# Performance work log

Hardware: AMD Instinct MI355X
Metric: run time of the kernel (lower is better)

Reference implementation:

```python
import jax, jax.numpy as jnp
from jax import lax

D_MODEL = 1024
BATCH = 2
SEQ = 8192
DEPTH = 4
DEC_BATCH = 128
DEC_SEQ = 1
PAST_LEN = 8192

N_A_LAYERS = DEPTH // 2
N_B_LAYERS = DEPTH - N_A_LAYERS
MIX_WIDTH = D_MODEL
XATTN_HEADS = 4
XATTN_WIDTH = MIX_WIDTH // 4
XATTN_HEAD_DIM = XATTN_WIDTH // XATTN_HEADS
N_MEM = 256
HGRN_WIDTH = MIX_WIDTH - XATTN_WIDTH
HGRN_HEAD_DIM = 128
HGRN_HEADS = HGRN_WIDTH // HGRN_HEAD_DIM
HGRN_CHUNK = 64
SWA_HEAD_DIM = 64
SWA_WIDTH = MIX_WIDTH - XATTN_WIDTH
SWA_HEADS = SWA_WIDTH // SWA_HEAD_DIM
SWA_KV_HEADS = 4
SWA_GROUP = SWA_HEADS // SWA_KV_HEADS
SWA_KV_WIDTH = SWA_KV_HEADS * SWA_HEAD_DIM
WINDOW = 128
ROPE_THETA = 10000.0
D_FF = 4 * D_MODEL
EPS = 1e-6


def rms_norm(x, gain):
    xf = x.astype(jnp.float32)
    y = xf * lax.rsqrt(jnp.mean(xf * xf, axis=-1, keepdims=True) + EPS)
    return (y * gain.astype(jnp.float32)).astype(x.dtype)


def rope(x, pos):
    half = x.shape[-1] // 2
    inv = ROPE_THETA ** (-jnp.arange(half, dtype=jnp.float32) / half)
    ang = pos.astype(jnp.float32)[:, None] * inv[None, :]
    cos = jnp.cos(ang)[None, :, None, :]
    sin = jnp.sin(ang)[None, :, None, :]
    xf = x.astype(jnp.float32)
    x1, x2 = xf[..., :half], xf[..., half:]
    return jnp.concatenate([x1 * cos - x2 * sin, x2 * cos + x1 * sin], axis=-1).astype(x.dtype)


def hgrn2_scan(q, k, v, log_f, s0):
    B, L, H, _ = q.shape
    C = min(HGRN_CHUNK, L)
    n = -(-L // C)
    pad = n * C - L

    def prep(a):
        a = jnp.pad(a.astype(jnp.float32), ((0, 0), (0, pad), (0, 0), (0, 0)))
        return a.reshape(B, n, C, H, a.shape[-1]).transpose(1, 0, 3, 2, 4)

    qc, kc, vc, gc = prep(q), prep(k), prep(v), prep(log_f)
    causal = jnp.tril(jnp.ones((C, C), dtype=bool))[:, :, None]

    def step(S, inp):
        qi, ki, vi, gi = inp
        b = jnp.cumsum(gi, axis=2)
        o_inter = jnp.einsum('bhtk,bhkv->bhtv', qi * jnp.exp(b), S)
        diff = b[:, :, :, None, :] - b[:, :, None, :, :]
        decay = jnp.exp(jnp.where(causal, diff, -jnp.inf))
        scores = jnp.einsum('bhtk,bhsk,bhtsk->bhts', qi, ki, decay)
        o = o_inter + jnp.einsum('bhts,bhsv->bhtv', scores, vi)
        b_last = b[:, :, -1:, :]
        S_new = jnp.exp(b_last[:, :, 0, :])[..., None] * S + jnp.einsum(
            'bhsk,bhsv->bhkv', ki * jnp.exp(b_last - b), vi)
        return S_new, o

    S_fin, o = lax.scan(step, s0.astype(jnp.float32), (qc, kc, vc, gc))
    o = o.transpose(1, 0, 3, 2, 4).reshape(B, n * C, H, -1)[:, :L]
    return o, S_fin.astype(s0.dtype)


def hgrn2_mix(proj, lb, g_gain, s0):
    B, L, _ = proj.shape
    q, f_logit, i_in, g = jnp.split(proj, 4, axis=-1)
    shp = (B, L, HGRN_HEADS, HGRN_HEAD_DIM)
    q = jax.nn.silu(q).reshape(shp)
    z = f_logit.astype(jnp.float32).reshape(shp)
    lbh = lb.astype(jnp.float32).reshape(HGRN_HEADS, HGRN_HEAD_DIM)
    log_f = jnp.log(lbh + (1.0 - lbh) * jax.nn.sigmoid(z))
    k = (1.0 - lbh) * jax.nn.sigmoid(-z)
    o, S = hgrn2_scan(q, k, i_in.reshape(shp), log_f, s0)
    o = rms_norm(o, g_gain.reshape(HGRN_HEADS, HGRN_HEAD_DIM)).reshape(B, L, HGRN_WIDTH)
    return (o * jax.nn.silu(g.astype(jnp.float32))).astype(proj.dtype), S


def swa_attend(q, k_ext, v_ext, sinks, base):
    B, L, H, d = q.shape
    QB = min(WINDOW, L)
    n = -(-L // QB)
    pad = n * QB - L
    padw = ((0, 0), (0, pad), (0, 0), (0, 0))
    q = jnp.pad(q, padw)
    k_ext = jnp.pad(k_ext, padw)
    v_ext = jnp.pad(v_ext, padw)
    kidx = jnp.arange(n)[:, None] * QB + jnp.arange(WINDOW + QB)[None, :]
    kb = k_ext[:, kidx]
    vb = v_ext[:, kidx]
    qb = q.reshape(B, n, QB, SWA_KV_HEADS, SWA_GROUP, d)
    qpos = base + jnp.arange(n * QB).reshape(n, QB)
    kpos = base - WINDOW + kidx
    rel = qpos[:, :, None] - kpos[:, None, :]
    mask = (rel >= 0) & (rel < WINDOW) & (kpos[:, None, :] >= 0)
    s = jnp.einsum('bnqhgd,bnkhd->bnhgqk', qb, kb,
                   preferred_element_type=jnp.float32) * (d ** -0.5)
    s = jnp.where(mask[None, :, None, None], s, -jnp.inf)
    sink = sinks.astype(jnp.float32).reshape(SWA_KV_HEADS, SWA_GROUP)[None, None, :, :, None, None]
    m = jnp.maximum(jnp.max(s, axis=-1, keepdims=True), sink)
    p = jnp.exp(s - m)
    den = jnp.sum(p, axis=-1, keepdims=True) + jnp.exp(sink - m)
    o = jnp.einsum('bnhgqk,bnkhd->bnqhgd', (p / den).astype(vb.dtype), vb)
    return o.reshape(B, n * QB, H, d)[:, :L]


def mem_attend(q, mk, mv):
    s = jnp.einsum('blhd,bmhd->bhlm', q, mk, preferred_element_type=jnp.float32) * (q.shape[-1] ** -0.5)
    p = jax.nn.softmax(s, axis=-1).astype(mv.dtype)
    return jnp.einsum('bhlm,bmhd->blhd', p, mv)


def lower_bounds(lb_logits):
    c = jnp.cumsum(jax.nn.softmax(lb_logits.astype(jnp.float32), axis=0), axis=0)
    return c - c[0:1]


def trunk(x, base, mem_k, mem_v, hgrn_s0, swa_k_past, swa_v_past,
          w_in_a, lb_logits, hgrn_norm, w_in_b, sinks, kv_norm, w_kv,
          w_out, norm_pre_mix, norm_post_mix, norm_pre_mlp, norm_post_mlp, w_up, w_down):
    B, L, _ = x.shape
    pos = base + jnp.arange(L)
    lbs = lower_bounds(lb_logits)
    h = x
    new_hgrn = []
    k_ext = swa_k_past
    v_ext = swa_v_past
    for l in range(DEPTH):
        if l == N_A_LAYERS:
            kv = rms_norm(h, kv_norm) @ w_kv
            k_new = rope(kv[..., :SWA_KV_WIDTH].reshape(B, L, SWA_KV_HEADS, SWA_HEAD_DIM), pos)
            v_new = kv[..., SWA_KV_WIDTH:].reshape(B, L, SWA_KV_HEADS, SWA_HEAD_DIM)
            k_ext = jnp.concatenate([swa_k_past, k_new.astype(swa_k_past.dtype)], axis=1)
            v_ext = jnp.concatenate([swa_v_past, v_new.astype(swa_v_past.dtype)], axis=1)
        hn = rms_norm(h, norm_pre_mix[l])
        if l < N_A_LAYERS:
            proj = hn @ w_in_a[l]
            tok_out, s_fin = hgrn2_mix(proj[..., :4 * HGRN_WIDTH], lbs[l], hgrn_norm[l], hgrn_s0[l])
            new_hgrn.append(s_fin)
            cq = proj[..., 4 * HGRN_WIDTH:]
        else:
            j = l - N_A_LAYERS
            proj = hn @ w_in_b[j]
            q = rope(proj[..., :SWA_WIDTH].reshape(B, L, SWA_HEADS, SWA_HEAD_DIM), pos)
            tok_out = swa_attend(q, k_ext.astype(q.dtype), v_ext.astype(q.dtype), sinks[j], base).reshape(B, L, SWA_WIDTH)
            cq = proj[..., SWA_WIDTH:]
        x_out = mem_attend(cq.reshape(B, L, XATTN_HEADS, XATTN_HEAD_DIM),
                           mem_k[l].astype(cq.dtype), mem_v[l].astype(cq.dtype)).reshape(B, L, XATTN_WIDTH)
        mix = jnp.concatenate([tok_out, x_out], axis=-1) @ w_out[l]
        h = h + rms_norm(mix, norm_post_mix[l])
        u = jnp.square(jax.nn.relu(rms_norm(h, norm_pre_mlp[l]) @ w_up[l]))
        h = h + rms_norm(u @ w_down[l], norm_post_mlp[l])
    return h, jnp.stack(new_hgrn), k_ext[:, -WINDOW:], v_ext[:, -WINDOW:]


def setup_inputs(seed: int = 0) -> dict:
    key = jax.random.key(seed)
    ks = iter(jax.random.split(key, 32))

    def nrm(shape, scale):
        return jax.random.normal(next(ks), shape, jnp.float32) * scale

    def gain(shape):
        return 1.0 + 0.05 * jax.random.normal(next(ks), shape, jnp.float32)

    mem_shape_c = (DEPTH, DEC_BATCH, N_MEM, XATTN_HEADS, XATTN_HEAD_DIM)
    swa_shape_c = (DEC_BATCH, WINDOW, SWA_KV_HEADS, SWA_HEAD_DIM)
    return {
        'x_prompt': nrm((BATCH, SEQ, D_MODEL), 1.0),
        'x_sample': nrm((DEC_BATCH, DEC_SEQ, D_MODEL), 1.0),
        'cache_mem_k': nrm(mem_shape_c, 1.0),
        'cache_mem_v': nrm(mem_shape_c, 1.0),
        'state_hgrn': nrm((N_A_LAYERS, DEC_BATCH, HGRN_HEADS, HGRN_HEAD_DIM, HGRN_HEAD_DIM), 0.5),
        'state_swa_k': nrm(swa_shape_c, 1.0),
        'state_swa_v': nrm(swa_shape_c, 1.0),
        'mem_prompt': nrm((BATCH, N_MEM, D_MODEL), 1.0),
        'mem_norm': gain((DEPTH, D_MODEL)),
        'w_mem_kv': nrm((DEPTH, D_MODEL, 2 * XATTN_WIDTH), D_MODEL ** -0.5),
        'w_in_a': nrm((N_A_LAYERS, D_MODEL, 4 * HGRN_WIDTH + XATTN_WIDTH), D_MODEL ** -0.5),
        'lb_logits': nrm((N_A_LAYERS, HGRN_WIDTH), 1.0),
        'hgrn_norm': gain((N_A_LAYERS, HGRN_WIDTH)),
        'w_in_b': nrm((N_B_LAYERS, D_MODEL, SWA_WIDTH + XATTN_WIDTH), D_MODEL ** -0.5),
        'sinks': nrm((N_B_LAYERS, SWA_HEADS), 0.5),
        'kv_norm': gain((D_MODEL,)),
        'w_kv': nrm((D_MODEL, 2 * SWA_KV_WIDTH), D_MODEL ** -0.5),
        'w_out': nrm((DEPTH, MIX_WIDTH, D_MODEL), MIX_WIDTH ** -0.5),
        'norm_pre_mix': gain((DEPTH, D_MODEL)),
        'norm_post_mix': gain((DEPTH, D_MODEL)),
        'norm_pre_mlp': gain((DEPTH, D_MODEL)),
        'norm_post_mlp': gain((DEPTH, D_MODEL)),
        'w_up': nrm((DEPTH, D_MODEL, D_FF), D_MODEL ** -0.5),
        'w_down': nrm((DEPTH, D_FF, D_MODEL), D_FF ** -0.5),
    }


def reference(x_prompt, x_sample, cache_mem_k, cache_mem_v, state_hgrn, state_swa_k, state_swa_v,
              mem_prompt, mem_norm, w_mem_kv, w_in_a, lb_logits, hgrn_norm, w_in_b, sinks,
              kv_norm, w_kv, w_out, norm_pre_mix, norm_post_mix, norm_pre_mlp, norm_post_mlp,
              w_up, w_down):
    Bp = x_prompt.shape[0]
    mk_list, mv_list = [], []
    for l in range(DEPTH):
        kv = rms_norm(mem_prompt, mem_norm[l]) @ w_mem_kv[l]
        mk_list.append(kv[..., :XATTN_WIDTH].reshape(Bp, N_MEM, XATTN_HEADS, XATTN_HEAD_DIM))
        mv_list.append(kv[..., XATTN_WIDTH:].reshape(Bp, N_MEM, XATTN_HEADS, XATTN_HEAD_DIM))
    mem_k_prompt = jnp.stack(mk_list)
    mem_v_prompt = jnp.stack(mv_list)

    hgrn0 = jnp.zeros((N_A_LAYERS, Bp, HGRN_HEADS, HGRN_HEAD_DIM, HGRN_HEAD_DIM), x_prompt.dtype)
    swa0 = jnp.zeros((Bp, WINDOW, SWA_KV_HEADS, SWA_HEAD_DIM), x_prompt.dtype)
    weights = (w_in_a, lb_logits, hgrn_norm, w_in_b, sinks, kv_norm, w_kv, w_out,
               norm_pre_mix, norm_post_mix, norm_pre_mlp, norm_post_mlp, w_up, w_down)

    y_prompt, hgrn_prompt, swa_k_prompt, swa_v_prompt = trunk(
        x_prompt, 0, mem_k_prompt, mem_v_prompt, hgrn0, swa0, swa0, *weights)
    y_sample, hgrn_sample, swa_k_sample, swa_v_sample = trunk(
        x_sample, PAST_LEN, cache_mem_k, cache_mem_v, state_hgrn, state_swa_k, state_swa_v, *weights)
    return (y_prompt, y_sample, mem_k_prompt, mem_v_prompt, hgrn_prompt, swa_k_prompt, swa_v_prompt,
            hgrn_sample, swa_k_sample, swa_v_sample)
```

## Files before the change

kernel.hip:

```cpp
#include <hip/hip_runtime.h>
#include <cstdio>
#include <cstdint>

#define LAS __attribute__((address_space(3)))
#define GAS __attribute__((address_space(1)))
typedef unsigned short bf16_t;
typedef short bf16x8 __attribute__((ext_vector_type(8)));
typedef short s16x4 __attribute__((ext_vector_type(4)));
typedef float f32x4 __attribute__((ext_vector_type(4)));
typedef float f32x2 __attribute__((ext_vector_type(2)));
typedef unsigned u32x4 __attribute__((ext_vector_type(4)));
typedef unsigned u32x2 __attribute__((ext_vector_type(2)));
typedef __bf16 bf16x2_t __attribute__((ext_vector_type(2)));

constexpr int D = 1024, SEQ = 8192, BP = 2, MP = BP * SEQ, BS = 128, MT = 16640  ;
constexpr int FF = 4096, NA = 3328, HW = 768, XW = 256, NMEM = 256;
constexpr int KVP = 128 + SEQ + 32;
constexpr float QSCALE = 0.18033688011112042f;
constexpr float LOG2E = 1.4426950408889634f;
constexpr float EPS = 1e-6f;
constexpr int NWAVES = 8, NTHR = 512;

constexpr size_t O_YP = 0, O_YS = O_YP + (size_t)MP * D, O_MK = O_YS + (size_t)BS * D, O_MV = O_MK + 524288, O_HP = O_MV + 524288,
                 O_SKP = O_HP + 393216, O_SVP = O_SKP + 65536, O_HS = O_SVP + 65536, O_SKS = O_HS + 25165824, O_SVS = O_SKS + 4194304, O_END = O_SVS + 4194304;
// ... 8 lines not shown
constexpr size_t WS_WOUT = WS_WINB1 + (size_t)1024 * 1024 * 2;
constexpr size_t WS_WUP = WS_WOUT + (size_t)4 * 1024 * 1024 * 2;
constexpr size_t WS_WDN = WS_WUP + (size_t)4 * 4096 * 1024 * 2;
constexpr size_t WS_H = WS_WDN + (size_t)4 * 4096 * 1024 * 2;
constexpr size_t WS_XN = WS_H + (size_t)MT * D * 4;
constexpr size_t WS_MN = WS_XN + (size_t)MT * D * 2;
constexpr size_t WS_ROPE = WS_MN + (size_t)512 * D * 2;
constexpr size_t WS_MKB = al256(WS_ROPE + (size_t)8193 * 32 * 8);
constexpr size_t WS_MVT = WS_MKB + (size_t)4 * 2 * 4 * 256 * 64 * 2;
constexpr size_t WS_KR = WS_MVT + (size_t)4 * 2 * 4 * 256 * 64 * 2;
constexpr size_t WS_VT = WS_KR + (size_t)2 * 4 * KVP * 64 * 2;
constexpr size_t WS_KSN = WS_VT + (size_t)2 * 4 * KVP * 64 * 2;
constexpr size_t WS_VSN = WS_KSN + (size_t)128 * 256 * 4;
constexpr size_t WS_ASEG = WS_VSN + (size_t)128 * 256 * 4;
constexpr size_t WS_RS2 = WS_ASEG + (size_t)12 * 16 * 128 * 4;
constexpr size_t WS_LBS = WS_RS2 + (size_t)MP * 4;
constexpr size_t WS_XCH = al256(WS_LBS + (size_t)2 * 768 * 4);
constexpr size_t WS_SMP = WS_XCH + (size_t)16 * 65536 * 8;
#define SBUF(T, off) ((T*)(ws + WS_SMP + (off)))
constexpr size_t SB_H0 = 0, SB_H1 = SB_H0 + (size_t)BS * D * 4, SB_Y1 = SB_H1 + (size_t)BS * D * 4, SB_Y2 = SB_Y1 + (size_t)BS * D * 4;
constexpr size_t SB_QS = SB_Y2 + (size_t)4 * BS * D * 4, SB_KK = SB_QS + (size_t)BS * HW * 2, SB_VV = SB_KK + (size_t)BS * HW * 2, SB_GG = SB_VV + (size_t)BS * HW * 2;
constexpr size_t SB_LF = SB_GG + (size_t)BS * HW * 2, SB_CQ = SB_LF + (size_t)BS * HW * 4, SB_MIX = SB_CQ + (size_t)BS * XW * 2, SB_HB = SB_MIX + (size_t)BS * D * 2, SB_END = SB_HB + (size_t)BS * FF * 2;

constexpr size_t WS_OV = al256(WS_SMP + SB_END);
constexpr size_t WS_MIX = WS_OV;
constexpr size_t WS_Y = WS_MIX + (size_t)MT * D * 2;
constexpr size_t WS_HB = WS_Y + (size_t)MT * D * 4;
constexpr size_t WS_QS = WS_MIX + (size_t)MT * D * 2;
constexpr size_t SZ_P768 = (size_t)MT * HW * 2;
constexpr size_t WS_KK = WS_QS + SZ_P768, WS_VV = WS_KK + SZ_P768, WS_GG = WS_VV + SZ_P768;
constexpr size_t WS_LF = WS_GG + SZ_P768;
// ... 299 lines not shown
#pragma unroll
            for (int j = 0; j < 4; ++j) s[r] += (v[r][j].x * v[r][j].x + v[r][j].y * v[r][j].y) + (v[r][j].z * v[r][j].z + v[r][j].w * v[r][j].w);
            s[r] = rsqrtf(wave_sum(s[r]) * (1.f / D) + EPS); }
        u32x2* o8 = (u32x2*)(XN + (size_t)m * D) + F.lane;
#pragma unroll
        for (int r = 0; r < 4; ++r)
#pragma unroll
            for (int j = 0; j < 4; ++j) { u32x2 w; w.x = cvtpk(v[r][j].x * s[r], v[r][j].y * s[r]); w.y = cvtpk(v[r][j].z * s[r], v[r][j].w * s[r]); o8[r * 256 + 64 * j] = w; }
    }
    bf16_t* MN = WSP(bf16_t, WS_MN);
    for (int m = gw; m < 512; m += NGW) rms_row_to_bf16(in_ptr(7) + (size_t)m * D, MN + (size_t)m * D, nullptr, F.lane);
    f32x2* rope = WSP(f32x2, WS_ROPE);
    const int gt = F.vcu * NTHR + F.tid, NGT = F.G * NTHR;
    for (int e = gt; e < 8193 * 32; e += NGT) { const int pos = e >> 5, i = e & 31; double rev = (double)pos * c_invfreq[i] * 0.15915494309189535; rev -= __builtin_rint(rev);
        const float rf = (float)rev; rope[e] = (f32x2){__builtin_amdgcn_cosf(rf), __builtin_amdgcn_sinf(rf)}; }
    { float* RS2 = WSP(float, WS_RS2); for (int e = gt; e < MP; e += NGT) RS2[e] = 1.0f; }
    { u32x4* xz = WSP(u32x4, WS_XCH); unsigned z = 0u; asm volatile("" : "+v"(z)); const u32x4 z4 = {z, z, z, z}; for (int e = gt; e < 16 * 65536 / 2; e += NGT) xz[e] = z4; }
    { float* LBS = WSP(float, WS_LBS); const float* lbl = in_ptr(11);
      for (int e = gt; e < HW; e += NGT) { LBS[e] = 0.f; LBS[HW + e] = fsigmoid(lbl[HW + e] - lbl[e]); } }
    bf16_t* KR = WSP(bf16_t, WS_KR); bf16_t* VT = WSP(bf16_t, WS_VT);
    for (int e = gt; e < 8 * 160 * 64; e += NGT) { const int bk = e / (160 * 64), r = (e / 64) % 160, d = e % 64; const int pos = r < 128 ? r : 128 + SEQ + (r - 128);
        KR[((size_t)bk * KVP + pos) * 64 + d] = 0; VT[((size_t)bk * 64 + d) * KVP + pos] = 0; }
}

enum { EK_MEMKV = 0, EK_INA = 1, EK_INB = 2, EK_F32 = 3, EK_UP = 4, EK_FUSED = 5 };
struct Epi {
    int kind, layer; unsigned char* ws; float* out;
    __device__ __forceinline__ void operator()(const f32x4 (&acc)[2][2][4][2], const pg8::Unit& u, int wr, int wc, int fr, int fq) const {
        asm volatile("" : "+v"(fr), "+v"(fq));
        const int row0 = u.pm * 256 + wr * 64 + fr, cl0 = wc * 32 + 8 * fq;
        const float* RS2 = WSP(float, WS_RS2);
        if (kind == EK_F32) {
            float* Y = WSP(float, WS_Y);
#pragma unroll
            for (int ai = 0; ai < 2; ++ai)
#pragma unroll
                for (int m = 0; m < 4; ++m) { float* rp = Y + (size_t)(row0 + ai * 128 + m * 16) * D + u.pn * 256 + cl0;
#pragma unroll
                    for (int bj = 0; bj < 2; ++bj) { *(f32x4*)(rp + bj * 128) = acc[ai][bj][m][0]; *(f32x4*)(rp + bj * 128 + 4) = acc[ai][bj][m][1]; } }
        } else if (kind == EK_UP) {
            bf16_t* HB = WSP(bf16_t, WS_HB);
#pragma unroll
            for (int ai = 0; ai < 2; ++ai)
#pragma unroll
                for (int m = 0; m < 4; ++m) { bf16_t* rp = HB + (size_t)(row0 + ai * 128 + m * 16) * FF + u.pn * 256 + cl0; const float rsc = RS2[row0 + ai * 128 + m * 16];
#pragma unroll
                    for (int bj = 0; bj < 2; ++bj) { f32x4 v0 = acc[ai][bj][m][0] * rsc, v1 = acc[ai][bj][m][1] * rsc;
#pragma unroll
                        for (int e = 0; e < 4; ++e) { const float r0 = fmaxf(v0[e], 0.f), r1 = fmaxf(v1[e], 0.f); v0[e] = r0 * r0; v1[e] = r1 * r1; }
                        u32x4 w; w.x = cvtpk(v0[0], v0[1]); w.y = cvtpk(v0[2], v0[3]); w.z = cvtpk(v1[0], v1[1]); w.w = cvtpk(v1[2], v1[3]);
                        *(u32x4*)(rp + bj * 128) = w; } }
        } else if (kind == EK_MEMKV) {
            const int l = u.pn >> 1, kv = u.pn & 1;
            float* of = out + (kv ? O_MV : O_MK);
            bf16_t* MKB = WSP(bf16_t, WS_MKB); bf16_t* MVT = WSP(bf16_t, WS_MVT);
#pragma unroll
            for (int ai = 0; ai < 2; ++ai)
#pragma unroll
                for (int m = 0; m < 4; ++m) { const int row = row0 + ai * 128 + m * 16, b = row >> 8, mm = row & 255;
#pragma unroll
                    for (int bj = 0; bj < 2; ++bj) { const int cc = bj * 128 + cl0, h = cc >> 6, d = cc & 63; const f32x4 v0 = acc[ai][bj][m][0], v1 = acc[ai][bj][m][1];
                        float* op = of + ((size_t)(l * 2 + b) * 256 + mm) * 256 + cc; *(f32x4*)op = v0; *(f32x4*)(op + 4) = v1;
                        if (kv == 0) { u32x4 w; w.x = cvtpk(v0[0], v0[1]); w.y = cvtpk(v0[2], v0[3]); w.z = cvtpk(v1[0], v1[1]); w.w = cvtpk(v1[2], v1[3]);
                            *(u32x4*)(MKB + ((size_t)((l * 2 + b) * 4 + h) * 256 + mm) * 64 + d) = w; }
                        else { bf16_t* vp = MVT + ((size_t)((l * 2 + b) * 4 + h) * 64 + d) * 256 + mm;
#pragma unroll
                            for (int e = 0; e < 4; ++e) { vp[(size_t)e * 256] = f2bf(v0[e]); vp[(size_t)(e + 4) * 256] = f2bf(v1[e]); } } } }
        } else if (kind == EK_INA) {
            const int sec = u.pn / 3, ct = u.pn % 3;
            bf16_t* QS = WSP(bf16_t, WS_QS); bf16_t* KK = WSP(bf16_t, WS_KK); bf16_t* VV = WSP(bf16_t, WS_VV); bf16_t* GG = WSP(bf16_t, WS_GG); float* LF = WSP(float, WS_LF); bf16_t* CQ = WSP(bf16_t, WS_CQ);
            if (sec == 4) {
#pragma unroll
                for (int ai = 0; ai < 2; ++ai)
#pragma unroll
                    for (int m = 0; m < 4; ++m) { bf16_t* rp = CQ + (size_t)(row0 + ai * 128 + m * 16) * XW + cl0; const float rsc = RS2[row0 + ai * 128 + m * 16];
#pragma unroll
                        for (int bj = 0; bj < 2; ++bj) { const f32x4 v0 = acc[ai][bj][m][0] * rsc, v1 = acc[ai][bj][m][1] * rsc; u32x4 w; w.x = cvtpk(v0[0], v0[1]); w.y = cvtpk(v0[2], v0[3]); w.z = cvtpk(v1[0], v1[1]); w.w = cvtpk(v1[2], v1[3]);
                            *(u32x4*)(rp + bj * 128) = w; } }
            } else if (sec == 1) {
                const float* LBS = WSP(float, WS_LBS) + layer * HW + ct * 256 + cl0;
                f32x4 lb4[2][2];
#pragma unroll
                for (int bj = 0; bj < 2; ++bj) { lb4[bj][0] = *(const f32x4*)(LBS + bj * 128); lb4[bj][1] = *(const f32x4*)(LBS + bj * 128 + 4); }
#pragma unroll
                for (int ai = 0; ai < 2; ++ai)
#pragma unroll
                    for (int m = 0; m < 4; ++m) { const size_t ro = (size_t)(row0 + ai * 128 + m * 16) * HW + ct * 256 + cl0; const float rsc = RS2[row0 + ai * 128 + m * 16];
#pragma unroll
                        for (int bj = 0; bj < 2; ++bj) { float lf[8], kk[8];
#pragma unroll
                            for (int e = 0; e < 8; ++e) { const float z = (e < 4 ? acc[ai][bj][m][0][e] : acc[ai][bj][m][1][e - 4]) * rsc;
                                const float t = fexp(-fabsf(z)), r = __builtin_amdgcn_rcpf(1.0f + t), big = r, small = t * r; const float sp = z >= 0.f ? big : small, sn = z >= 0.f ? small : big;
                                const float l1 = e < 4 ? lb4[bj][0][e] : lb4[bj][1][e - 4], f = l1 + (1.0f - l1) * sp, k = (1.0f - l1) * sn;
                                lf[e] = flog(f); kk[e] = k; }
                            *(f32x4*)(LF + ro + bj * 128) = (f32x4){lf[0], lf[1], lf[2], lf[3]}; *(f32x4*)(LF + ro + bj * 128 + 4) = (f32x4){lf[4], lf[5], lf[6], lf[7]};
                            u32x4 w; w.x = cvtpk(kk[0], kk[1]); w.y = cvtpk(kk[2], kk[3]); w.z = cvtpk(kk[4], kk[5]); w.w = cvtpk(kk[6], kk[7]);
                            *(u32x4*)(KK + ro + bj * 128) = w; } }
            } else {
                bf16_t* dst = sec == 0 ? QS : (sec == 2 ? VV : GG); const bool act = sec != 2;
#pragma unroll
                for (int ai = 0; ai < 2; ++ai)
#pragma unroll
                    for (int m = 0; m < 4; ++m) { bf16_t* rp = dst + (size_t)(row0 + ai * 128 + m * 16) * HW + ct * 256 + cl0; const float rsc = RS2[row0 + ai * 128 + m * 16];
#pragma unroll
                        for (int bj = 0; bj < 2; ++bj) { f32x4 v0 = acc[ai][bj][m][0] * rsc, v1 = acc[ai][bj][m][1] * rsc;
                            if (act) {
#pragma unroll
                                for (int e = 0; e < 4; ++e) { v0[e] = fsilu(v0[e]); v1[e] = fsilu(v1[e]); } }
                            u32x4 w; w.x = cvtpk(v0[0], v0[1]); w.y = cvtpk(v0[2], v0[3]); w.z = cvtpk(v1[0], v1[1]); w.w = cvtpk(v1[2], v1[3]);
                            *(u32x4*)(rp + bj * 128) = w; } }
            }
        } else {
            bf16_t* QR = WSP(bf16_t, WS_QS); bf16_t* CQ = WSP(bf16_t, WS_CQ); bf16_t* KR = WSP(bf16_t, WS_KR); bf16_t* VT = WSP(bf16_t, WS_VT);
            float* KSN = WSP(float, WS_KSN); float* VSN = WSP(float, WS_VSN); const f32x2* rope = WSP(f32x2, WS_ROPE);
            const int pn = u.pn;
#pragma unroll
            for (int ai = 0; ai < 2; ++ai)
#pragma unroll
                for (int m = 0; m < 4; ++m) { const int row = row0 + ai * 128 + m * 16; const int pos = row < MP ? (row & (SEQ - 1)) : SEQ; const int b = row >> 13, t = row & (SEQ - 1);
#pragma unroll
                    for (int bj = 0; bj < 2; ++bj) { const int cc = bj * 128 + cl0; const float rsc = RS2[row < MP ? row : 0]; f32x4 v0 = acc[ai][bj][m][0] * rsc, v1 = acc[ai][bj][m][1] * rsc;
                        if (pn == 3) { u32x4 w; w.x = cvtpk(v0[0], v0[1]); w.y = cvtpk(v0[2], v0[3]); w.z = cvtpk(v1[0], v1[1]); w.w = cvtpk(v1[2], v1[3]); *(u32x4*)(CQ + (size_t)row * XW + cc) = w; }
                        else if (pn == 5) {
                            const int kvh = cc >> 6, d = cc & 63;
                            if (row < MP) { bf16_t* vp = VT + ((size_t)((b * 4 + kvh) * 64 + d)) * KVP + 128 + t;
#pragma unroll
                                for (int e = 0; e < 4; ++e) { vp[(size_t)e * KVP] = f2bf(v0[e]); vp[(size_t)(e + 4) * KVP] = f2bf(v1[e]); }
                                if (t >= SEQ - 128) { float* op = out + O_SVP + ((size_t)(b * 128 + (t - (SEQ - 128))) * 4 + kvh) * 64 + d; *(f32x4*)op = v0; *(f32x4*)(op + 4) = v1; } }
                            else if (row < MP + BS) { const int bs = row - MP; float* op = out + O_SVS + ((size_t)(bs * 128 + 127) * 4 + kvh) * 64 + d; *(f32x4*)op = v0; *(f32x4*)(op + 4) = v1;
                                float* sp = VSN + (size_t)(bs * 4 + kvh) * 64 + d; *(f32x4*)sp = v0; *(f32x4*)(sp + 4) = v1; }
                        } else {
                            const int hh = cc >> 6, i0 = (cc & 63) >> 1; const f32x2* rp = rope + (size_t)pos * 32 + i0;
                            float o[8];
#pragma unroll
                            for (int p = 0; p < 4; ++p) { const f32x2 cs = rp[p]; const float x1 = p < 2 ? v0[2 * p] : v1[2 * p - 4], x2 = p < 2 ? v0[2 * p + 1] : v1[2 * p - 3];
                                o[2 * p] = x1 * cs.x - x2 * cs.y; o[2 * p + 1] = x2 * cs.x + x1 * cs.y; }
// ... 72 lines not shown
            for (int n = 0; n < 2; ++n) gp[bj][n] = *(const f32x4*)(gpost + col0 + bj * 128 + 4 * n);
#pragma unroll
        for (int ai = 0; ai < 2; ++ai)
#pragma unroll
            for (int m = 0; m < 4; ++m) { const int r = ai * 128 + wr * 64 + m * 16 + fr; const float rs = S[r]; const size_t off = (size_t)(u.pm * 256 + r) * D + col0;
#pragma unroll
                for (int bj = 0; bj < 2; ++bj)
#pragma unroll
                    for (int n = 0; n < 2; ++n) { f32x4 bs;
                        if (ai == 0) { const u32x2 hw = bpk[0][m][bj][n]; bs = (f32x4){bflo(hw.x), bfhi(hw.x), bflo(hw.y), bfhi(hw.y)}; }
                        else if (base) bs = *(const f32x4*)(base + off + bj * 128 + 4 * n);
                        else { const u32x2 hw = *(const u32x2*)(hb_in + off + bj * 128 + 4 * n); bs = (f32x4){bflo(hw.x), bfhi(hw.x), bflo(hw.y), bfhi(hw.y)}; }
                        acc[ai][bj][m][n] = bs + acc[ai][bj][m][n] * rs * gp[bj][n]; }
                asm volatile("" : "+v"(acc[ai][0][m][0]), "+v"(acc[ai][0][m][1]), "+v"(acc[ai][1][m][0]), "+v"(acc[ai][1][m][1]));
                if (m & 1) asm volatile("" ::: "memory"); }
        if (xn) st2.run(acc, u, wr, wc, fr, fq, lds, wid, lane);
#pragma unroll
        for (int ai = 0; ai < 2; ++ai)
#pragma unroll
            for (int m = 0; m < 4; ++m) { const int r = ai * 128 + wr * 64 + m * 16 + fr; const size_t off = (size_t)(u.pm * 256 + r) * D + col0;
                if (xn && u.pn == 0 && wc == 0 && fq == 0) ((float*)xn)[u.pm * 256 + r] = S[r];
#pragma unroll
                for (int bj = 0; bj < 2; ++bj) { const f32x4 x0 = acc[ai][bj][m][0], x1 = acc[ai][bj][m][1];
                    if (hout) { *(f32x4*)(hout + off + bj * 128) = x0; *(f32x4*)(hout + off + bj * 128 + 4) = x1; }
                    else { u32x4 hw; hw.x = cvtpk(x0[0], x0[1]); hw.y = cvtpk(x0[2], x0[3]); hw.z = cvtpk(x1[0], x1[1]); hw.w = cvtpk(x1[2], x1[3]); *(u32x4*)(hb_out + off + bj * 128) = hw; }
                }
                asm volatile("" ::: "memory"); }
    }
};

__device__ __forceinline__ void norm_phase(Frame& F, const float* gpost, bool final_out) {
    unsigned char* ws = F.ws;
    const int gw = F.vcu * NWAVES + F.wave, NGW = F.G * NWAVES, lane = F.lane;
    float* H = WSP(float, WS_H); const float* Y = WSP(float, WS_Y); bf16_t* XN = WSP(bf16_t, WS_XN);
    f32x4 gp[4];
#pragma unroll
// ... 280 lines not shown
}
template <int NKB, bool SWA>
__device__ __forceinline__ void attn16(const bf16x8 (&qf)[2], LAS const unsigned char* lds, int koff, bf16_t* Orow0, int o_ld, float sink2, bool has_sink, int t0, int lane) {
    constexpr int NKS = (NKB + 1) / 2, NKP = 2 * NKS;
    const int fr = lane & 15, g = lane >> 4;
    LAS const unsigned char* Kl = lds + AL_K + (koff + fr) * AL_KROW + g * 16;
    LAS const unsigned char* Vl = lds + AL_V + fr * AL_VROW + (koff + 4 * g) * 2;
    f32x4 s[NKP];
#pragma unroll
    for (int blk = 0; blk < NKP; ++blk) { s[blk] = zero4();
        if (blk < NKB) {
#pragma unroll
            for (int ks = 0; ks < 2; ++ks) { const bf16x8 kf = *(const LAS bf16x8*)(Kl + blk * 16 * AL_KROW + ks * 64); s[blk] = mfma16(kf, qf[ks], s[blk]); } }
        if ((blk & 3) == 3) asm volatile("" ::: "memory"); }
    float m = -1e30f;
    if (SWA) { const int lo = max(fr + 1, 128 - t0), hi = fr + 128;
#pragma unroll
        for (int blk = 0; blk < NKP; ++blk)
#pragma unroll
            for (int i = 0; i < 4; ++i) { const int kidx = 16 * blk + 4 * g + i; if (blk >= NKB || kidx < lo || kidx > hi) s[blk][i] = -1e30f; } }
#pragma unroll
    for (int blk = 0; blk < NKB; ++blk)
#pragma unroll
        for (int i = 0; i < 4; ++i) m = fmaxf(m, s[blk][i]);
    m = fmaxf(m, __shfl_xor(m, 16)); m = fmaxf(m, __shfl_xor(m, 32));
    if (has_sink) m = fmaxf(m, sink2);
    float l = 0.f;
#pragma unroll
    for (int blk = 0; blk < NKP; ++blk)
#pragma unroll
        for (int i = 0; i < 4; ++i) { const float p = (blk < NKB) ? __builtin_amdgcn_exp2f(s[blk][i] - m) : 0.f; s[blk][i] = p; l += p; }
    l += __shfl_xor(l, 16); l += __shfl_xor(l, 32);
    if (has_sink) l += __builtin_amdgcn_exp2f(sink2 - m);
    const float inv = __builtin_amdgcn_rcpf(l);
    f32x4 o[4];
// ... 162 lines not shown
#pragma unroll
        for (int j = 0; j < 8; ++j) h[j] = *(const f32x4*)(Hin + (size_t)row * D + 4 * c + 128 * j);
    }
    float ss2 = 0.f;
#pragma unroll
    for (int j = 0; j < 8; ++j) { ss2 += (h[j].x * h[j].x + h[j].y * h[j].y) + (h[j].z * h[j].z + h[j].w * h[j].w); if (write_h) *(f32x4*)(Hout + (size_t)row * D + 4 * c + 128 * j) = h[j]; }
    ss2 += __shfl_xor(ss2, 1); ss2 += __shfl_xor(ss2, 2); ss2 += __shfl_xor(ss2, 4); ss2 += __shfl_xor(ss2, 8); ss2 += __shfl_xor(ss2, 16);
    const float rstd2 = rsqrtf(ss2 * (1.f / D) + EPS);
#pragma unroll
    for (int j = 0; j < 8; ++j) { u32x2 w; w.x = cvtpk(h[j].x * rstd2, h[j].y * rstd2); w.y = cvtpk(h[j].z * rstd2, h[j].w * rstd2); *(LAS u32x2*)(F.lds + SL_X + r * SL_XROW + (4 * c + 128 * j) * 2) = w; }
}
__device__ __forceinline__ void sample_copy_slab(Frame& F, const bf16_t* A, int lda) {
#pragma unroll
    for (int j = 0; j < 4; ++j) { const int p = F.tid + NTHR * j, r = p >> 7, c = p & 127; *(LAS u32x4*)(F.lds + SL_X + r * SL_XROW + c * 16) = *(const u32x4*)(A + (size_t)r * lda + c * 8); }
}
__device__ __forceinline__ void sample_wave_gemm(f32x4& acc, LAS const unsigned char* lds, const bf16_t* Wt, int ldw, int n0, int lane) {
    const int fr = lane & 15, g = lane >> 4;
    acc = zero4();
    const bf16_t* wp = Wt + (size_t)(n0 + fr) * ldw + g * 8; LAS const unsigned char* xp = lds + SL_X + fr * SL_XROW + g * 16;
    bf16x8 wf[32];
#pragma unroll
    for (int k = 0; k < 32; ++k) wf[k] = *(const bf16x8*)(wp + k * 32);
#pragma unroll
    for (int k = 0; k < 32; ++k) { const bf16x8 xf = *(const LAS bf16x8*)(xp + k * 64); acc = mfma16(wf[k], xf, acc); }
}

__device__ __forceinline__ void sample_epi_ina(Frame& F, const f32x4& v, int row, int c, int layer) {
    unsigned char* ws = F.ws;
    if (c >= 3072) { u32x2 w; w.x = cvtpk(v[0], v[1]); w.y = cvtpk(v[2], v[3]); *(u32x2*)(SBUF(bf16_t, SB_CQ) + (size_t)row * XW + (c - 3072)) = w; return; }
    const int sec = c / HW, cl = c - sec * HW; const size_t o = (size_t)row * HW + cl;
    if (sec == 1) { const f32x4 lb = *(const f32x4*)(WSP(float, WS_LBS) + layer * HW + cl); float lf[4], kk[4];
#pragma unroll
        for (int e = 0; e < 4; ++e) { const float z = v[e], t = fexp(-fabsf(z)), r = __builtin_amdgcn_rcpf(1.0f + t), big = r, small = t * r; const float sp = z >= 0.f ? big : small, sn = z >= 0.f ? small : big;
            const float f = lb[e] + (1.0f - lb[e]) * sp; lf[e] = flog(f); kk[e] = (1.0f - lb[e]) * sn; }
        *(f32x4*)(SBUF(float, SB_LF) + o) = (f32x4){lf[0], lf[1], lf[2], lf[3]}; u32x2 w; w.x = cvtpk(kk[0], kk[1]); w.y = cvtpk(kk[2], kk[3]); *(u32x2*)(SBUF(bf16_t, SB_KK) + o) = w;
    } else { f32x4 x = v; if (sec != 2) {
#pragma unroll
// ... 10 lines not shown
#pragma unroll
    for (int p = 0; p < 2; ++p) { const f32x2 cs = rp[p]; const float x1 = v[2 * p], x2 = v[2 * p + 1]; o[2 * p] = x1 * cs.x - x2 * cs.y; o[2 * p + 1] = x2 * cs.x + x1 * cs.y; }
    if (c < 768) { u32x2 w; w.x = cvtpk(o[0], o[1]); w.y = cvtpk(o[2], o[3]); *(u32x2*)(SBUF(bf16_t, SB_QS) + (size_t)row * HW + c) = w; }
    else { const int hh = cc >> 6; float* op = F.out + O_SKS + ((size_t)(row * 128 + 127) * 4 + hh) * 64; float* sp = WSP(float, WS_KSN) + (size_t)(row * 4 + hh) * 64;
#pragma unroll
        for (int p = 0; p < 2; ++p) { op[i0 + p] = o[2 * p]; op[i0 + p + 32] = o[2 * p + 1]; sp[i0 + p] = o[2 * p]; sp[i0 + p + 32] = o[2 * p + 1]; } }
}

__device__ __forceinline__ void sample_gemm_a(Frame& F, int u, int kind, int layer) {
    unsigned char* ws = F.ws;
    const int N = kind == SK_INA ? NA : (kind == SK_UP ? FF : (layer == 2 ? 1536 : 1024)), NC = N / 128, rg = u / NC, cc = u - rg * NC;
    const int upd = kind == SK_UP ? 2 * layer + 1 : 2 * layer;
    const float* Hin = upd == 0 ? in_ptr(1) : SBUF(float, (upd & 1) ? SB_H0 : SB_H1); float* Hout = SBUF(float, (upd & 1) ? SB_H1 : SB_H0);
    const float* Y = upd == 0 ? nullptr : (kind == SK_UP ? SBUF(float, SB_Y1) : SBUF(float, SB_Y2));
    const float* gpost = kind == SK_UP ? in_ptr(19) + layer * D : in_ptr(21) + (layer - 1) * D;
    sample_norm_slab(F, rg, Hin, Hout, Y, kind == SK_UP ? 1 : 4, gpost, cc == 0);
    __syncthreads();
    const bf16_t* Wt = kind == SK_INA ? WSP(bf16_t, WS_WINA + (size_t)layer * SZ_WINA) : (kind == SK_UP ? WSP(bf16_t, WS_WUP + (size_t)layer * 8388608) : (layer == 2 ? WSP(bf16_t, WS_WINB0) : WSP(bf16_t, WS_WINB1)));
    const int n0 = cc * 128 + F.wave * 16, fr = F.lane & 15, g = F.lane >> 4, row = 16 * rg + fr;
    f32x4 acc[1]; sample_wave_gemm(acc[0], F.lds, Wt, D, n0, F.lane);
#pragma unroll
    for (int t = 0; t < 1; ++t) { const int c = n0 + 16 * t + 4 * g;
        if (kind == SK_UP) { f32x4 x = acc[t];
#pragma unroll
            for (int e = 0; e < 4; ++e) { const float r = fmaxf(x[e], 0.f); x[e] = r * r; }
            u32x2 w; w.x = cvtpk(x[0], x[1]); w.y = cvtpk(x[2], x[3]); *(u32x2*)(SBUF(bf16_t, SB_HB) + (size_t)row * FF + c) = w; }
        else if (kind == SK_INA) sample_epi_ina(F, acc[t], row, c, layer);
        else sample_epi_inb(F, acc[t], row, c); }
    __syncthreads();
}
__device__ __forceinline__ void sample_gemm_b(Frame& F, int u, int kind, int layer) {
    unsigned char* ws = F.ws;
    const int ks = kind == SK_DOWN ? (u & 3) : 0, uu = kind == SK_DOWN ? (u >> 2) : u, rg = uu >> 3, cc = uu & 7;
    const bf16_t* A = kind == SK_DOWN ? SBUF(bf16_t, SB_HB) + (size_t)(16 * rg) * FF + ks * 1024 : SBUF(bf16_t, SB_MIX) + (size_t)(16 * rg) * D;
    sample_copy_slab(F, A, kind == SK_DOWN ? FF : D);
    __syncthreads();
    const bf16_t* Wt = kind == SK_DOWN ? WSP(bf16_t, WS_WDN + (size_t)layer * 8388608) + ks * 1024 : WSP(bf16_t, WS_WOUT + (size_t)layer * 2097152);
    const int n0 = cc * 128 + F.wave * 16, fr = F.lane & 15, g = F.lane >> 4, row = 16 * rg + fr;
    f32x4 acc[1]; sample_wave_gemm(acc[0], F.lds, Wt, kind == SK_DOWN ? FF : D, n0, F.lane);
    float* Yo = kind == SK_DOWN ? SBUF(float, SB_Y2) + (size_t)ks * BS * D : SBUF(float, SB_Y1);
    *(f32x4*)(Yo + (size_t)row * D + n0 + 4 * g) = acc[0];
    __syncthreads();
}
__device__ __forceinline__ void sample_final(Frame& F, int rg) {
    unsigned char* ws = F.ws;
    sample_norm_slab(F, rg, SBUF(float, SB_H1), F.out + O_YS, SBUF(float, SB_Y2), 4, in_ptr(21) + 3 * D, true);
    __syncthreads();
}

enum { OP_PROLOGUE = 0, OP_GEMM, OP_MIXA, OP_H2, OP_H3, OP_MIXB, OP_NORM, OP_NONE };
struct Phase { int op, layer; unsigned long long aoff, boff; int M, N, K, ekind, cshift, nobar, sk, sl; };
#define PH_GEMM(l, A, B, M, N, K, ek, cs, nb, sk, sl) {OP_GEMM, l, A, B, M, N, K, ek, cs, nb, sk, sl}
#define PH_WO(l, sk, sl) PH_GEMM(l, WS_MIX, WS_WOUT + (size_t)(l) * 2097152, MP, D, D, EK_FUSED, 2 * (l), 0, sk, sl)
#define PH_UP(l, sk, sl) PH_GEMM(l, WS_H, WS_WUP + (size_t)(l) * 8388608, MP, FF, D, EK_UP, 0, 0, sk, sl)
// ... 95 lines not shown
        }
    }
}

extern "C" void kernel_launch(void* const* d_in, const int* in_sizes, int n_in, void* d_out, int out_size, void* d_ws, size_t ws_size, hipStream_t stream) {
    static int grid = 0;
    if (grid == 0) {
        if (n_in != 24 || (size_t)out_size != O_END || ws_size < WS_END) { fprintf(stderr, "kernel_launch: unexpected shapes: n_in %d out %d ws %zu (need %zu)\n", n_in, out_size, ws_size, (size_t)WS_END); grid = -1; return; }
        int dev = 0, cus = 0, per_cu = 0;
        if (hipGetDevice(&dev) != hipSuccess || hipDeviceGetAttribute(&cus, hipDeviceAttributeMultiprocessorCount, dev) != hipSuccess) { grid = -1; return; }
        if (hipFuncSetAttribute((const void*)yoco_fwd, hipFuncAttributeMaxDynamicSharedMemorySize, LDS_BYTES) != hipSuccess) { fprintf(stderr, "kernel_launch: hipFuncSetAttribute failed\n"); grid = -1; return; }
        if (hipOccupancyMaxActiveBlocksPerMultiprocessor(&per_cu, (const void*)yoco_fwd, NTHR, LDS_BYTES) != hipSuccess || per_cu < 1) { fprintf(stderr, "kernel_launch: occupancy query says %d blocks per CU\n", per_cu); (void)hipGetLastError(); grid = -1; return; }
        grid = cus;
    }
    if (grid < 0) return;
    (void)hipMemsetAsync((char*)d_ws + WS_CTL, 0, CTL_BYTES, stream);
    Args a{};
    for (int i = 0; i < 24; ++i) a.in[i] = (const float*)d_in[i];
    a.out = (float*)d_out; a.ws = (unsigned char*)d_ws;
    void* params[] = {&a};
    hipError_t e = hipLaunchCooperativeKernel((const void*)yoco_fwd, dim3(grid), dim3(NTHR), params, LDS_BYTES, stream);
    if (e != hipSuccess) fprintf(stderr, "kernel_launch: cooperative launch failed: %s (grid %d)\n", hipGetErrorString(e), grid);
}
```

Before: 2.337 ms.

## Fuse row sum-of-squares into GEMM epilogue, prefetch sample weights, simplify SWA mask

The residual GEMM epilogue now writes partial per-tile row sums of squares into a 16-slot-per-row buffer, and downstream epilogues compute the RMS scale from those partials. This replaces the separate second-stage norm pass. The decode sample GEMMs issue their weight-fragment loads before the norm and copy work and the barrier, so global weight latency overlaps that work. The sliding-window mask gets a fast path that only touches the edge blocks when the window is full, and the control-region memset is shrunk to a fixed 64KB. The cost is more workspace for the partials, a slightly different summation order, and more live registers.

```diff
diff --git a/kernel.hip b/kernel.hip
--- a/kernel.hip
+++ b/kernel.hip
@@ -46,7 +46,7 @@
 constexpr size_t WS_VSN = WS_KSN + (size_t)128 * 256 * 4;
 constexpr size_t WS_ASEG = WS_VSN + (size_t)128 * 256 * 4;
 constexpr size_t WS_RS2 = WS_ASEG + (size_t)12 * 16 * 128 * 4;
-constexpr size_t WS_LBS = WS_RS2 + (size_t)MP * 4;
+constexpr size_t WS_LBS = WS_RS2 + (size_t)MP * 16 * 4;
 constexpr size_t WS_XCH = al256(WS_LBS + (size_t)2 * 768 * 4);
 constexpr size_t WS_SMP = WS_XCH + (size_t)16 * 65536 * 8;
 #define SBUF(T, off) ((T*)(ws + WS_SMP + (off)))
@@ -376,7 +376,7 @@
     const int gt = F.vcu * NTHR + F.tid, NGT = F.G * NTHR;
     for (int e = gt; e < 8193 * 32; e += NGT) { const int pos = e >> 5, i = e & 31; double rev = (double)pos * c_invfreq[i] * 0.15915494309189535; rev -= __builtin_rint(rev);
         const float rf = (float)rev; rope[e] = (f32x2){__builtin_amdgcn_cosf(rf), __builtin_amdgcn_sinf(rf)}; }
-    { float* RS2 = WSP(float, WS_RS2); for (int e = gt; e < MP; e += NGT) RS2[e] = 1.0f; }
+    { float* RS2 = WSP(float, WS_RS2); for (int e = gt; e < MP * 16; e += NGT) RS2[e] = (e & 15) == 0 ? 1024.0f * (1.0f - EPS) : 0.f; }
     { u32x4* xz = WSP(u32x4, WS_XCH); unsigned z = 0u; asm volatile("" : "+v"(z)); const u32x4 z4 = {z, z, z, z}; for (int e = gt; e < 16 * 65536 / 2; e += NGT) xz[e] = z4; }
     { float* LBS = WSP(float, WS_LBS); const float* lbl = in_ptr(11);
       for (int e = gt; e < HW; e += NGT) { LBS[e] = 0.f; LBS[HW + e] = fsigmoid(lbl[HW + e] - lbl[e]); } }
@@ -392,6 +392,7 @@
         asm volatile("" : "+v"(fr), "+v"(fq));
         const int row0 = u.pm * 256 + wr * 64 + fr, cl0 = wc * 32 + 8 * fq;
         const float* RS2 = WSP(float, WS_RS2);
+#define ROW_SCALE(row_) ({ const f32x4* p4_ = (const f32x4*)(RS2 + (size_t)(row_) * 16); const f32x4 q4_ = (p4_[0] + p4_[1]) + (p4_[2] + p4_[3]); rsqrtf(((q4_[0] + q4_[1]) + (q4_[2] + q4_[3])) * (1.f / 1024.f) + EPS); })
         if (kind == EK_F32) {
             float* Y = WSP(float, WS_Y);
 #pragma unroll
@@ -405,7 +406,7 @@
 #pragma unroll
             for (int ai = 0; ai < 2; ++ai)
 #pragma unroll
-                for (int m = 0; m < 4; ++m) { bf16_t* rp = HB + (size_t)(row0 + ai * 128 + m * 16) * FF + u.pn * 256 + cl0; const float rsc = RS2[row0 + ai * 128 + m * 16];
+                for (int m = 0; m < 4; ++m) { bf16_t* rp = HB + (size_t)(row0 + ai * 128 + m * 16) * FF + u.pn * 256 + cl0; const float rsc = ROW_SCALE(row0 + ai * 128 + m * 16);
 #pragma unroll
                     for (int bj = 0; bj < 2; ++bj) { f32x4 v0 = acc[ai][bj][m][0] * rsc, v1 = acc[ai][bj][m][1] * rsc;
 #pragma unroll
@@ -435,7 +436,7 @@
 #pragma unroll
                 for (int ai = 0; ai < 2; ++ai)
 #pragma unroll
-                    for (int m = 0; m < 4; ++m) { bf16_t* rp = CQ + (size_t)(row0 + ai * 128 + m * 16) * XW + cl0; const float rsc = RS2[row0 + ai * 128 + m * 16];
+                    for (int m = 0; m < 4; ++m) { bf16_t* rp = CQ + (size_t)(row0 + ai * 128 + m * 16) * XW + cl0; const float rsc = ROW_SCALE(row0 + ai * 128 + m * 16);
 #pragma unroll
                         for (int bj = 0; bj < 2; ++bj) { const f32x4 v0 = acc[ai][bj][m][0] * rsc, v1 = acc[ai][bj][m][1] * rsc; u32x4 w; w.x = cvtpk(v0[0], v0[1]); w.y = cvtpk(v0[2], v0[3]); w.z = cvtpk(v1[0], v1[1]); w.w = cvtpk(v1[2], v1[3]);
                             *(u32x4*)(rp + bj * 128) = w; } }
@@ -447,7 +448,7 @@
 #pragma unroll
                 for (int ai = 0; ai < 2; ++ai)
 #pragma unroll
-                    for (int m = 0; m < 4; ++m) { const size_t ro = (size_t)(row0 + ai * 128 + m * 16) * HW + ct * 256 + cl0; const float rsc = RS2[row0 + ai * 128 + m * 16];
+                    for (int m = 0; m < 4; ++m) { const size_t ro = (size_t)(row0 + ai * 128 + m * 16) * HW + ct * 256 + cl0; const float rsc = ROW_SCALE(row0 + ai * 128 + m * 16);
 #pragma unroll
                         for (int bj = 0; bj < 2; ++bj) { float lf[8], kk[8];
 #pragma unroll
@@ -463,7 +464,7 @@
 #pragma unroll
                 for (int ai = 0; ai < 2; ++ai)
 #pragma unroll
-                    for (int m = 0; m < 4; ++m) { bf16_t* rp = dst + (size_t)(row0 + ai * 128 + m * 16) * HW + ct * 256 + cl0; const float rsc = RS2[row0 + ai * 128 + m * 16];
+                    for (int m = 0; m < 4; ++m) { bf16_t* rp = dst + (size_t)(row0 + ai * 128 + m * 16) * HW + ct * 256 + cl0; const float rsc = ROW_SCALE(row0 + ai * 128 + m * 16);
 #pragma unroll
                         for (int bj = 0; bj < 2; ++bj) { f32x4 v0 = acc[ai][bj][m][0] * rsc, v1 = acc[ai][bj][m][1] * rsc;
                             if (act) {
@@ -481,7 +482,7 @@
 #pragma unroll
                 for (int m = 0; m < 4; ++m) { const int row = row0 + ai * 128 + m * 16; const int pos = row < MP ? (row & (SEQ - 1)) : SEQ; const int b = row >> 13, t = row & (SEQ - 1);
 #pragma unroll
-                    for (int bj = 0; bj < 2; ++bj) { const int cc = bj * 128 + cl0; const float rsc = RS2[row < MP ? row : 0]; f32x4 v0 = acc[ai][bj][m][0] * rsc, v1 = acc[ai][bj][m][1] * rsc;
+                    for (int bj = 0; bj < 2; ++bj) { const int cc = bj * 128 + cl0; const float rsc = ROW_SCALE(row < MP ? row : 0); f32x4 v0 = acc[ai][bj][m][0] * rsc, v1 = acc[ai][bj][m][1] * rsc;
                         if (pn == 3) { u32x4 w; w.x = cvtpk(v0[0], v0[1]); w.y = cvtpk(v0[2], v0[3]); w.z = cvtpk(v1[0], v1[1]); w.w = cvtpk(v1[2], v1[3]); *(u32x4*)(CQ + (size_t)row * XW + cc) = w; }
                         else if (pn == 5) {
                             const int kvh = cc >> 6, d = cc & 63;
@@ -584,12 +585,24 @@
                         acc[ai][bj][m][n] = bs + acc[ai][bj][m][n] * rs * gp[bj][n]; }
                 asm volatile("" : "+v"(acc[ai][0][m][0]), "+v"(acc[ai][0][m][1]), "+v"(acc[ai][1][m][0]), "+v"(acc[ai][1][m][1]));
                 if (m & 1) asm volatile("" ::: "memory"); }
-        if (xn) st2.run(acc, u, wr, wc, fr, fq, lds, wid, lane);
+        if (xn) {
+            float* rp = (float*)xn;
+#pragma unroll
+            for (int ai = 0; ai < 2; ++ai)
+#pragma unroll
+                for (int m = 0; m < 4; ++m) { float s = 0.f;
+#pragma unroll
+                    for (int bj = 0; bj < 2; ++bj)
+#pragma unroll
+                        for (int n = 0; n < 2; ++n) { const f32x4 x = acc[ai][bj][m][n]; s += (x[0] * x[0] + x[1] * x[1]) + (x[2] * x[2] + x[3] * x[3]); }
+                    s += __shfl_xor(s, 16); s += __shfl_xor(s, 32);
+                    if (fq == 0) rp[(size_t)(u.pm * 256 + ai * 128 + wr * 64 + m * 16 + fr) * 16 + u.pn * 4 + wc] = s; }
+        }
 #pragma unroll
         for (int ai = 0; ai < 2; ++ai)
 #pragma unroll
             for (int m = 0; m < 4; ++m) { const int r = ai * 128 + wr * 64 + m * 16 + fr; const size_t off = (size_t)(u.pm * 256 + r) * D + col0;
-                if (xn && u.pn == 0 && wc == 0 && fq == 0) ((float*)xn)[u.pm * 256 + r] = S[r];
+
 #pragma unroll
                 for (int bj = 0; bj < 2; ++bj) { const f32x4 x0 = acc[ai][bj][m][0], x1 = acc[ai][bj][m][1];
                     if (hout) { *(f32x4*)(hout + off + bj * 128) = x0; *(f32x4*)(hout + off + bj * 128 + 4) = x1; }
@@ -900,11 +913,15 @@
             for (int ks = 0; ks < 2; ++ks) { const bf16x8 kf = *(const LAS bf16x8*)(Kl + blk * 16 * AL_KROW + ks * 64); s[blk] = mfma16(kf, qf[ks], s[blk]); } }
         if ((blk & 3) == 3) asm volatile("" ::: "memory"); }
     float m = -1e30f;
-    if (SWA) { const int lo = max(fr + 1, 128 - t0), hi = fr + 128;
-#pragma unroll
-        for (int blk = 0; blk < NKP; ++blk)
-#pragma unroll
-            for (int i = 0; i < 4; ++i) { const int kidx = 16 * blk + 4 * g + i; if (blk >= NKB || kidx < lo || kidx > hi) s[blk][i] = -1e30f; } }
+    if (SWA) {
+        if (t0 >= 128) {
+#pragma unroll
+            for (int i = 0; i < 4; ++i) { if (4 * g + i <= fr) s[0][i] = -1e30f; if (4 * g + i > fr) s[8][i] = -1e30f; }
+        } else { const int lo = max(fr + 1, 128 - t0), hi = fr + 128;
+#pragma unroll
+            for (int blk = 0; blk < NKB; ++blk)
+#pragma unroll
+                for (int i = 0; i < 4; ++i) { const int kidx = 16 * blk + 4 * g + i; if (kidx < lo || kidx > hi) s[blk][i] = -1e30f; } } }
 #pragma unroll
     for (int blk = 0; blk < NKB; ++blk)
 #pragma unroll
@@ -1097,13 +1114,14 @@
 #pragma unroll
     for (int j = 0; j < 4; ++j) { const int p = F.tid + NTHR * j, r = p >> 7, c = p & 127; *(LAS u32x4*)(F.lds + SL_X + r * SL_XROW + c * 16) = *(const u32x4*)(A + (size_t)r * lda + c * 8); }
 }
-__device__ __forceinline__ void sample_wave_gemm(f32x4& acc, LAS const unsigned char* lds, const bf16_t* Wt, int ldw, int n0, int lane) {
-    const int fr = lane & 15, g = lane >> 4;
+__device__ __forceinline__ void sample_wave_wload(bf16x8 (&wf)[32], const bf16_t* Wt, int ldw, int n0, int lane) {
+    const bf16_t* wp = Wt + (size_t)(n0 + (lane & 15)) * ldw + (lane >> 4) * 8;
+#pragma unroll
+    for (int k = 0; k < 32; ++k) wf[k] = *(const bf16x8*)(wp + k * 32);
+}
+__device__ __forceinline__ void sample_wave_gemm(f32x4& acc, const bf16x8 (&wf)[32], LAS const unsigned char* lds, int lane) {
     acc = zero4();
-    const bf16_t* wp = Wt + (size_t)(n0 + fr) * ldw + g * 8; LAS const unsigned char* xp = lds + SL_X + fr * SL_XROW + g * 16;
-    bf16x8 wf[32];
-#pragma unroll
-    for (int k = 0; k < 32; ++k) wf[k] = *(const bf16x8*)(wp + k * 32);
+    LAS const unsigned char* xp = lds + SL_X + (lane & 15) * SL_XROW + (lane >> 4) * 16;
 #pragma unroll
     for (int k = 0; k < 32; ++k) { const bf16x8 xf = *(const LAS bf16x8*)(xp + k * 64); acc = mfma16(wf[k], xf, acc); }
 }
@@ -1144,11 +1162,12 @@
     const float* Hin = upd == 0 ? in_ptr(1) : SBUF(float, (upd & 1) ? SB_H0 : SB_H1); float* Hout = SBUF(float, (upd & 1) ? SB_H1 : SB_H0);
     const float* Y = upd == 0 ? nullptr : (kind == SK_UP ? SBUF(float, SB_Y1) : SBUF(float, SB_Y2));
     const float* gpost = kind == SK_UP ? in_ptr(19) + layer * D : in_ptr(21) + (layer - 1) * D;
-    sample_norm_slab(F, rg, Hin, Hout, Y, kind == SK_UP ? 1 : 4, gpost, cc == 0);
-    __syncthreads();
     const bf16_t* Wt = kind == SK_INA ? WSP(bf16_t, WS_WINA + (size_t)layer * SZ_WINA) : (kind == SK_UP ? WSP(bf16_t, WS_WUP + (size_t)layer * 8388608) : (layer == 2 ? WSP(bf16_t, WS_WINB0) : WSP(bf16_t, WS_WINB1)));
     const int n0 = cc * 128 + F.wave * 16, fr = F.lane & 15, g = F.lane >> 4, row = 16 * rg + fr;
-    f32x4 acc[1]; sample_wave_gemm(acc[0], F.lds, Wt, D, n0, F.lane);
+    bf16x8 wf[32]; sample_wave_wload(wf, Wt, D, n0, F.lane);
+    sample_norm_slab(F, rg, Hin, Hout, Y, kind == SK_UP ? 1 : 4, gpost, cc == 0);
+    __syncthreads();
+    f32x4 acc[1]; sample_wave_gemm(acc[0], wf, F.lds, F.lane);
 #pragma unroll
     for (int t = 0; t < 1; ++t) { const int c = n0 + 16 * t + 4 * g;
         if (kind == SK_UP) { f32x4 x = acc[t];
@@ -1163,11 +1182,12 @@
     unsigned char* ws = F.ws;
     const int ks = kind == SK_DOWN ? (u & 3) : 0, uu = kind == SK_DOWN ? (u >> 2) : u, rg = uu >> 3, cc = uu & 7;
     const bf16_t* A = kind == SK_DOWN ? SBUF(bf16_t, SB_HB) + (size_t)(16 * rg) * FF + ks * 1024 : SBUF(bf16_t, SB_MIX) + (size_t)(16 * rg) * D;
-    sample_copy_slab(F, A, kind == SK_DOWN ? FF : D);
-    __syncthreads();
     const bf16_t* Wt = kind == SK_DOWN ? WSP(bf16_t, WS_WDN + (size_t)layer * 8388608) + ks * 1024 : WSP(bf16_t, WS_WOUT + (size_t)layer * 2097152);
     const int n0 = cc * 128 + F.wave * 16, fr = F.lane & 15, g = F.lane >> 4, row = 16 * rg + fr;
-    f32x4 acc[1]; sample_wave_gemm(acc[0], F.lds, Wt, kind == SK_DOWN ? FF : D, n0, F.lane);
+    bf16x8 wf[32]; sample_wave_wload(wf, Wt, kind == SK_DOWN ? FF : D, n0, F.lane);
+    sample_copy_slab(F, A, kind == SK_DOWN ? FF : D);
+    __syncthreads();
+    f32x4 acc[1]; sample_wave_gemm(acc[0], wf, F.lds, F.lane);
     float* Yo = kind == SK_DOWN ? SBUF(float, SB_Y2) + (size_t)ks * BS * D : SBUF(float, SB_Y1);
     *(f32x4*)(Yo + (size_t)row * D + n0 + 4 * g) = acc[0];
     __syncthreads();
@@ -1293,7 +1313,7 @@
         grid = cus;
     }
     if (grid < 0) return;
-    (void)hipMemsetAsync((char*)d_ws + WS_CTL, 0, CTL_BYTES, stream);
+    (void)hipMemsetAsync((char*)d_ws + WS_CTL, 0, 65536, stream);
     Args a{};
     for (int i = 0; i < 24; ++i) a.in[i] = (const float*)d_in[i];
     a.out = (float*)d_out; a.ws = (unsigned char*)d_ws;
```

Measured after the change: 2.334 ms. Within noise of the previous version (-0.1%).
